# Optimization experiments

Hardware: AMD Instinct MI355X
Metric: run time of the kernel (lower is better)

## Reference

```python
import jax, jax.numpy as jnp
from jax import lax
import numpy as np

D_MODEL = 2048
BATCH = 2
SEQ = 4096
DEPTH = 2
DEC_BATCH = 8
DEC_SEQ = 4
PAST_LEN = 16384
PAGE_SIZE = 128

POOL_WIDTH = D_MODEL // 2
POOL_WINDOWS = (2, 4, 8, 16)
POOL_GROUPS = len(POOL_WINDOWS)
POOL_GROUP_DIM = POOL_WIDTH // POOL_GROUPS
POOL_STATE = max(POOL_WINDOWS) - 1
N_HEADS = 16
HEAD_DIM = 64
N_KV_HEADS = 4
GQA = N_HEADS // N_KV_HEADS
ATT_WIDTH = N_HEADS * HEAD_DIM
KV_WIDTH = N_KV_HEADS * HEAD_DIM
N_KV_ROWS = 4
N_KV_PROJ = 6
BLOCK = 64
TOP_N = 16
WINDOW = 512
Q_BLOCK = 64
N_ATT_GATES = 3
SSM_WIDTH = D_MODEL // 2
SSM_GROUP_DIM = 16
SSM_GROUPS = SSM_WIDTH // SSM_GROUP_DIM
SSM_STATE = 64
DT_MIN = 0.001
DT_MAX = 0.1
N_BRANCH = 3
EPS = 1e-6
NEG = -1e30
FORCE = 1e4
IN_SPLITS = (POOL_WIDTH, POOL_WIDTH, ATT_WIDTH, N_KV_PROJ * KV_WIDTH, N_HEADS * N_ATT_GATES,
             ATT_WIDTH, SSM_WIDTH, SSM_WIDTH, N_BRANCH * D_MODEL)
D_IN = sum(IN_SPLITS)
IN_OFFSETS = tuple(int(v) for v in np.cumsum(IN_SPLITS)[:-1])


def _rmsnorm(x, g):
    x32 = x.astype(jnp.float32)
    y = x32 * lax.rsqrt(jnp.mean(x32 * x32, axis=-1, keepdims=True) + EPS)
    return (y * g.astype(jnp.float32)).astype(x.dtype)


def _pool_mixer(u, prefix, q0, w_pool, pool_scale):
    b, s, _ = u.shape
    ext = jnp.concatenate([prefix.astype(u.dtype), u], axis=1)
    e32 = ext.astype(jnp.float32)
    cs = jnp.cumsum(e32, axis=1)
    cs = jnp.concatenate([jnp.zeros_like(cs[:, :1]), cs], axis=1)
    pos = q0 + jnp.arange(s, dtype=jnp.int32)
    end = POOL_STATE + 1
    means = []
    for gi, w in enumerate(POOL_WINDOWS):
        lo, hi = gi * POOL_GROUP_DIM, (gi + 1) * POOL_GROUP_DIM
        tot = cs[:, end:end + s, lo:hi] - cs[:, end - w:end - w + s, lo:hi]
        cnt = jnp.minimum(pos + 1, w).astype(jnp.float32)
        means.append(tot / cnt[None, :, None])
    diff = jnp.concatenate(means, axis=-1) - e32[:, POOL_STATE:]
    diff = diff.reshape(b, s, POOL_GROUPS, POOL_GROUP_DIM)
    y = jnp.einsum('bsgc,gcd->bsgd', diff, w_pool.astype(jnp.float32)).reshape(b, s, POOL_WIDTH)
    y = y * pool_scale.astype(jnp.float32)
    return y.astype(u.dtype), ext[:, -POOL_STATE:]


def _block_gather(kb, ix):
    return kb[ix]


_gather_bk = jax.vmap(jax.vmap(_block_gather))


def _nsa_mixer(q, kv_new, gate_logits, kv_past, win_prefix, win_pos0, win_keep, pe_cmp, w_phi):
    b, s, _ = q.shape
    f32 = jnp.float32
    t0 = kv_past.shape[1]
    scale = HEAD_DIM ** -0.5
    q = q.reshape(b, s, N_KV_HEADS, GQA, HEAD_DIM)
    kvn = kv_new.reshape(b, s, N_KV_PROJ, N_KV_HEADS, HEAD_DIM)
    full = jnp.concatenate([kv_past.astype(kvn.dtype), kvn[:, :, :N_KV_ROWS]], axis=1)
    t = t0 + s
    nb = -(-t // BLOCK)
    full = jnp.pad(full, ((0, 0), (0, nb * BLOCK - t), (0, 0), (0, 0), (0, 0)))
    blk = full.reshape(b, nb, BLOCK, N_KV_ROWS, N_KV_HEADS, HEAD_DIM)
    kc = jnp.einsum('bnlkd,lde->bnke', blk[:, :, :, 0] + pe_cmp[0][:, None, :], w_phi[0])
    vc = jnp.einsum('bnlkd,lde->bnke', blk[:, :, :, 1] + pe_cmp[1][:, None, :], w_phi[1])
    pos = t0 + jnp.arange(s, dtype=jnp.int32)
    nidx = jnp.arange(nb, dtype=jnp.int32)
    sc = jnp.einsum('bskgd,bnkd->bkgsn', q, kc).astype(f32) * scale
    cvalid = nidx[None, :] < ((pos + 1) // BLOCK)[:, None]
    pc = jax.nn.softmax(jnp.where(cvalid, sc, NEG), axis=-1) * cvalid
    o_cmp = jnp.einsum('bkgsn,bnkd->bskgd', pc.astype(vc.dtype), vc)
    imp = pc.sum(axis=2)
    cur = (pos // BLOCK)[:, None]
    forced = (nidx[None] == 0) | (nidx[None] == cur) | (nidx[None] == cur - 1)
    score = jnp.where(forced, FORCE, jnp.where(nidx[None] < cur, imp, NEG))
    n_sel = min(TOP_N, nb)
    top_val, top_idx = lax.top_k(score, n_sel)
    sel_ok = top_val > NEG / 2
    ks_b = jnp.moveaxis(blk[:, :, :, 2], 3, 1)
    vs_b = jnp.moveaxis(blk[:, :, :, 3], 3, 1)
    kw_full = jnp.concatenate([win_prefix[:, :, 0].astype(kvn.dtype), kvn[:, :, 4]], axis=1)
    vw_full = jnp.concatenate([win_prefix[:, :, 1].astype(kvn.dtype), kvn[:, :, 5]], axis=1)
    lp = win_prefix.shape[1]
    qb = Q_BLOCK if s % Q_BLOCK == 0 else s
    nq = s // qb
    q_blocks = jnp.moveaxis(q.reshape(b, nq, qb, N_KV_HEADS, GQA, HEAD_DIM), 1, 0)
    idx_blocks = jnp.moveaxis(top_idx.reshape(b, N_KV_HEADS, nq, qb, n_sel), 2, 0)
    ok_blocks = jnp.moveaxis(sel_ok.reshape(b, N_KV_HEADS, nq, qb, n_sel), 2, 0)
    pos_blocks = pos.reshape(nq, qb)
    starts = jnp.arange(nq, dtype=jnp.int32) * qb
    coff = jnp.arange(BLOCK, dtype=jnp.int32)
    woff = jnp.arange(lp + qb, dtype=jnp.int32)

    def sparse_block(args):
        qx, ix, ok, pq, st = args
        kg = _gather_bk(ks_b, ix)
        vg = _gather_bk(vs_b, ix)
        ss = jnp.einsum('bqkgd,bkqjcd->bkgqjc', qx, kg).astype(f32) * scale
        kpos = ix[..., None] * BLOCK + coff
        m = ok[..., None] & (kpos <= pq[None, None, :, None, None])
        ss = jnp.where(m[:, :, None], ss, NEG)
        ps = jax.nn.softmax(ss.reshape(ss.shape[:4] + (-1,)), axis=-1).reshape(ss.shape)
        o_sel = jnp.einsum('bkgqjc,bkqjcd->bqkgd', ps.astype(vg.dtype), vg)
        kw = lax.dynamic_slice_in_dim(kw_full, st, lp + qb, axis=1)
        vw = lax.dynamic_slice_in_dim(vw_full, st, lp + qb, axis=1)
        kp = win_pos0 + st + woff
        sw = jnp.einsum('bqkgd,btkd->bkgqt', qx, kw).astype(f32) * scale
        mw = (kp[None] >= 0) & (kp[None] <= pq[:, None]) & (kp[None] > pq[:, None] - WINDOW)
        pw = jax.nn.softmax(jnp.where(mw, sw, NEG), axis=-1)
        o_win = jnp.einsum('bkgqt,btkd->bqkgd', pw.astype(vw.dtype), vw)
        return o_sel, o_win

    o_sel, o_win = lax.map(sparse_block, (q_blocks, idx_blocks, ok_blocks, pos_blocks, starts))
    o_sel = jnp.moveaxis(o_sel, 0, 1).reshape(b, s, N_KV_HEADS, GQA, HEAD_DIM)
    o_win = jnp.moveaxis(o_win, 0, 1).reshape(b, s, N_KV_HEADS, GQA, HEAD_DIM)
    g = jax.nn.sigmoid(gate_logits.astype(f32)).reshape(b, s, N_KV_HEADS, GQA, N_ATT_GATES)
    o = (g[..., 0:1] * o_cmp.astype(f32) + g[..., 1:2] * o_sel.astype(f32)
         + g[..., 2:3] * o_win.astype(f32))
    win_state = jnp.stack([kw_full[:, -win_keep:], vw_full[:, -win_keep:]], axis=2)
    return o.reshape(b, s, ATT_WIDTH).astype(kvn.dtype), kvn[:, :, :N_KV_ROWS], win_state


def _complex_affine_combine(e1, e2):
    a1r, a1i, b1r, b1i = e1
    a2r, a2i, b2r, b2i = e2
    return (a2r * a1r - a2i * a1i, a2r * a1i + a2i * a1r,
            a2r * b1r - a2i * b1i + b2r, a2r * b1i + a2i * b1r + b2i)


def _ssm_mixer(u, h0, lam_re, lam_im, log_step, b_re, b_im, c_re, c_im, d_skip, w_glu):
    b, s, _ = u.shape
    f32 = jnp.float32
    u32 = u.astype(f32).reshape(b, s, SSM_GROUPS, SSM_GROUP_DIM)
    lr, li = lam_re.astype(f32), lam_im.astype(f32)
    dt = jnp.exp(log_step.astype(f32))[:, None]
    mag = jnp.exp(lr * dt)
    ab_re, ab_im = mag * jnp.cos(li * dt), mag * jnp.sin(li * dt)
    den = lr * lr + li * li
    co_re = ((ab_re - 1.0) * lr + ab_im * li) / den
    co_im = (ab_im * lr - (ab_re - 1.0) * li) / den
    br, bi = b_re.astype(f32), b_im.astype(f32)
    bb_re = co_re[..., None] * br - co_im[..., None] * bi
    bb_im = co_re[..., None] * bi + co_im[..., None] * br
    bu_re = jnp.einsum('bsgc,gnc->bsgn', u32, bb_re)
    bu_im = jnp.einsum('bsgc,gnc->bsgn', u32, bb_im)
    h0r, h0i = h0[:, 0].astype(f32), h0[:, 1].astype(f32)
    bu_re = bu_re.at[:, 0].add(ab_re * h0r - ab_im * h0i)
    bu_im = bu_im.at[:, 0].add(ab_re * h0i + ab_im * h0r)
    a_re = jnp.broadcast_to(ab_re, bu_re.shape)
    a_im = jnp.broadcast_to(ab_im, bu_im.shape)
    _, _, hr, hi = lax.associative_scan(_complex_affine_combine, (a_re, a_im, bu_re, bu_im), axis=1)
    y = (jnp.einsum('gcn,bsgn->bsgc', c_re.astype(f32), hr)
         - jnp.einsum('gcn,bsgn->bsgc', c_im.astype(f32), hi))
    y = y.reshape(b, s, SSM_WIDTH) + d_skip.astype(f32) * u.astype(f32)
    z = jax.nn.gelu(y)
    out = z * jax.nn.sigmoid(z @ w_glu.astype(f32))
    new_state = jnp.stack([hr[:, -1], hi[:, -1]], axis=1)
    return out.astype(u.dtype), new_state.astype(h0.dtype)


def _layer(x, kv_past, win_prefix, win_pos0, win_keep, pool_prefix, ssm_h0, lw):
    (g_pre, g_post, w_in, w_pool, pool_scale, pe_cmp, w_phi, lam_re, lam_im, log_step,
     b_re, b_im, c_re, c_im, d_skip, w_glu, w_br_pool, w_br_nsa, w_br_ssm, w_out) = lw
    b, s, _ = x.shape
    q0 = kv_past.shape[1]
    h = _rmsnorm(x, g_pre)
    proj = h @ w_in
    pu, pz, q, kv, ag, az, su, sz, mg = jnp.split(proj, IN_OFFSETS, axis=-1)
    y_pool, pool_state = _pool_mixer(pu, pool_prefix, q0, w_pool, pool_scale)
    y_att, kv_rows, win_state = _nsa_mixer(q, kv, ag, kv_past, win_prefix, win_pos0, win_keep,
                                           pe_cmp, w_phi)
    y_ssm, ssm_state = _ssm_mixer(su, ssm_h0, lam_re, lam_im, log_step, b_re, b_im, c_re, c_im,
                                  d_skip, w_glu)
    br_pool = (y_pool * jax.nn.silu(pz)) @ w_br_pool
    br_att = (y_att * jax.nn.silu(az)) @ w_br_nsa
    br_ssm = (y_ssm * jax.nn.silu(sz)) @ w_br_ssm
    gm = jax.nn.sigmoid(mg.reshape(b, s, N_BRANCH, D_MODEL))
    merged = gm[:, :, 0] * br_pool + gm[:, :, 1] * br_att + gm[:, :, 2] * br_ssm
    out = merged @ w_out
    return x + _rmsnorm(out, g_post), kv_rows, win_state, pool_state, ssm_state


def setup_inputs(seed: int = 0) -> dict:
# ... rest of the reference not shown
```

## Files before the change

### kernel.hip

```cpp
#define MK_PER_PHASE 0
#include <hip/hip_runtime.h>
#include <cstdio>
#include <cstdint>

#ifndef MK_PER_PHASE
#define MK_PER_PHASE 0
#endif

#define LAS __attribute__((address_space(3)))
#define GAS __attribute__((address_space(1)))
typedef unsigned short bf16_t;
typedef short bf16x8 __attribute__((ext_vector_type(8)));
typedef float f32x4 __attribute__((ext_vector_type(4)));
typedef float f32x2 __attribute__((ext_vector_type(2)));
typedef float f32x16 __attribute__((ext_vector_type(16)));
typedef unsigned u32x4 __attribute__((ext_vector_type(4)));
typedef unsigned u32x2 __attribute__((ext_vector_type(2)));
typedef __bf16 bf16x2_t __attribute__((ext_vector_type(2)));

constexpr int DM = 2048, SEQ = 4096, PB = 2, SB = 8, SQ = 4, PAST = 16384;
constexpr int MPT = PB * SEQ;
constexpr int MROWS = MPT + SB * SQ;
constexpr int MPAD = 8448;
constexpr int DIN = 13872, NPROJ = 14080;
// ... 466 lines not shown
#pragma unroll
    for (int j = 0; j < 8; ++j) { const f32x4 gg = gr[64 * j]; u32x2 w; w.x = pk2(v[j].x * rstd * gg.x, v[j].y * rstd * gg.y); w.y = pk2(v[j].z * rstd * gg.z, v[j].w * rstd * gg.w); o8[64 * j] = w; }
}
__device__ __forceinline__ const float* x_row_l0(const Frame& F, int m) {
    const GAS float* s0 = (const GAS float*)FIN(IN_XP); const GAS float* s1 = (const GAS float*)FIN(IN_XS);
    asm volatile("" : "+s"(s0), "+s"(s1));
    return (const float*)(m < MPT ? s0 + (size_t)m * DM : s1 + (size_t)(m - MPT) * DM); }

__device__ __forceinline__ void phase_prologue(Frame& F) {
    LAS float* scr = (LAS float*)(F.lds + F.wave * 16640);
    const int lane = F.lane;
    constexpr int I_WIN = 32 * (NPROJ / 64), I_GLU = 16 * 16, I_BR = 16 * 32, I_OUT = 32 * 32, I_POOL = 4 * 4, I_PHI = 1;
    constexpr int PER_L = I_WIN + I_GLU + 3 * I_BR + I_OUT + 4 * I_POOL + 128 * I_PHI;
    for (int it = F.gw; it < 2 * PER_L; it += F.ngw) {
        const int l = it / PER_L; int r = it % PER_L;
        if (r < I_WIN) { const int kb = r / (NPROJ / 64), nb = r % (NPROJ / 64);
            transpose_item(FIN(IN_WIN) + (size_t)l * DM * DIN, DIN, DM, (bf16_t*)(F.ws + WS_WIN + l * al1m(SZ_WIN)), 64 * kb, 64 * nb, scr, lane, MapWin()); continue; } r -= I_WIN;
        if (r < I_GLU) { const int kb = r / 16, nb = r % 16;
            transpose_item(FIN(IN_WGLU) + (size_t)l * 1024 * 1024, 1024, 1024, (bf16_t*)(F.ws + WS_WGLU + l * al1m(SZ_WGLU)), 64 * kb, 64 * nb, scr, lane, MapId()); continue; } r -= I_GLU;
        if (r < 3 * I_BR) { const int z = r / I_BR, rr = r % I_BR, kb = rr / 32, nb = rr % 32;
            const float* src = FIN(IN_WBRP + z) + (size_t)l * 1024 * 2048;
            transpose_item(src, 2048, 1024, (bf16_t*)(F.ws + WS_WBR + l * al1m(SZ_WBR)) + (size_t)z * 2048 * 1024, 64 * kb, 64 * nb, scr, lane, MapId()); continue; } r -= 3 * I_BR;
        if (r < I_OUT) { const int kb = r / 32, nb = r % 32;
            transpose_item(FIN(IN_WOUT) + (size_t)l * 2048 * 2048, 2048, 2048, (bf16_t*)(F.ws + WS_WOUT + l * al1m(SZ_WOUT)), 64 * kb, 64 * nb, scr, lane, MapId()); continue; } r -= I_OUT;
        if (r < 4 * I_POOL) { const int z = r / I_POOL, rr = r % I_POOL, kb = rr / 4, nb = rr % 4;
            transpose_item(FIN(IN_WPOOL) + ((size_t)l * 4 + z) * 65536, 256, 256, (bf16_t*)(F.ws + WS_WPOOL + l * al1m(SZ_WPOOL)) + (size_t)z * 65536, 64 * kb, 64 * nb, scr, lane, MapId()); continue; } r -= 4 * I_POOL;
        {
            transpose_item(FIN(IN_WPHI) + ((size_t)l * 128 + r) * 4096, 64, 64, (bf16_t*)(F.ws + WS_WPHI + l * al1m(SZ_WPHI)) + (size_t)r * 4096, 0, 0, scr, lane, MapId()); }
    }
    for (int it = F.gw; it < 64; it += F.ngw) {
        const int l = it >> 5, j = (it >> 4) & 1, part = it & 15;
        const float* pe = FIN(IN_PE) + ((size_t)(l * 2 + j) * 64 + part * 4) * 64;
        const float* wp = FIN(IN_WPHI) + ((size_t)(l * 2 + j) * 64 + part * 4) * 4096;
        float s = 0.f;
#pragma unroll 16
        for (int i = 0; i < 256; ++i) s += pe[i] * wp[(size_t)i * 64 + lane];
        ((float*)(F.ws + WS_PEBP + l * al1m(SZ_PEBP)))[(j * 16 + part) * 64 + lane] = s;
    }
    for (int it = F.gw * 64 + lane; it < 2 * 4096; it += F.ngw * 64) {
        const int l = it >> 12, g = (it >> 6) & 63, n = it & 63;
        const double dt = exp_d((double)FIN(IN_LSTEP)[l * 64 + g]);
        const double lr = (double)FIN(IN_LRE)[(l * 64 + g) * 64 + n], li = (double)FIN(IN_LIM)[(l * 64 + g) * 64 + n];
        const double mag = exp_d(lr * dt); double sn, cs; sincos_d(li * dt, sn, cs);
        const double ar = mag * cs, ai = mag * sn, den = lr * lr + li * li;
        const double cr = ((ar - 1.0) * lr + ai * li) / den, ci = (ai * lr - (ar - 1.0) * li) / den;
        double pr = ar, pi = ai;
#pragma unroll
        for (int k = 0; k < 7; ++k) { const double t = pr * pr - pi * pi; pi = 2.0 * pr * pi; pr = t; }
        float* ab = (float*)(F.ws + WS_SAB + l * al1m(SZ_SAB)) + (g * 64 + n) * 4;
        ab[0] = (float)ar; ab[1] = (float)ai; ab[2] = (float)pr; ab[3] = (float)pi;
        float* bb = (float*)(F.ws + WS_SBB + l * al1m(SZ_SBB)) + (size_t)g * 16 * 128;
        const float* bre = FIN(IN_BRE) + ((size_t)(l * 64 + g) * 64 + n) * 16; const float* bim = FIN(IN_BIM) + ((size_t)(l * 64 + g) * 64 + n) * 16;
        unsigned* bb16 = (unsigned*)(F.ws + WS_SBB16 + l * al1m(SZ_SBB16));
        for (int c = 0; c < 16; c += 2) { const double br0 = bre[c], bi0 = bim[c], br1 = bre[c + 1], bi1 = bim[c + 1];
            const float r0 = (float)(cr * br0 - ci * bi0), i0 = (float)(cr * bi0 + ci * br0), r1 = (float)(cr * br1 - ci * bi1), i1 = (float)(cr * bi1 + ci * br1);
            bb[c * 128 + n] = r0; bb[c * 128 + 64 + n] = i0; bb[(c + 1) * 128 + n] = r1; bb[(c + 1) * 128 + 64 + n] = i1;
            bb16[(((g * 2 + 0) * 64 + n) * 16 + c) >> 1] = pk2(r0, r1); bb16[(((g * 2 + 1) * 64 + n) * 16 + c) >> 1] = pk2(i0, i1); }
        bf16_t* cm = (bf16_t*)(F.ws + WS_SCM + l * al1m(SZ_SCM)) + (size_t)g * 16 * 128;
        const float* cre = FIN(IN_CRE) + (size_t)(l * 64 + g) * 16 * 64; const float* cim = FIN(IN_CIM) + (size_t)(l * 64 + g) * 16 * 64;
        for (int c = 0; c < 16; ++c) *(unsigned*)(cm + c * 128 + 2 * n) = pk2(cre[c * 64 + n], -cim[c * 64 + n]);
    }
    bf16_t* H = (bf16_t*)(F.ws + WS_H);
    for (int m = F.gw; m < MROWS; m += F.ngw) rms_row_to_bf16(x_row_l0(F, m), FIN(IN_GPRE), H + (size_t)m * DM, lane);
}

__device__ __forceinline__ void phase_norm(Frame& F, int l) {
    const int lane = F.lane;
    const bf16_t* outb = (const bf16_t*)(F.ws + WS_OUTB);
    float* y0 = (float*)(F.ws + WS_Y0);
    bf16_t* H = (bf16_t*)(F.ws + WS_H);
    for (int r = F.bid; r < MROWS - MPT; r += F.G) {
        const int m = MPT + r, c0 = F.wave * 256 + 4 * lane;
        LAS float* red = (LAS float*)F.lds;
        const float* xrow = l == 0 ? FIN(IN_XS) + (size_t)r * DM : y0 + (size_t)m * DM;
        float* yrow = l == 0 ? y0 + (size_t)m * DM : F.out + O_YS + (size_t)r * DM;
        const f32x4 o = unpack4(*(const u32x2*)(outb + (size_t)m * DM + c0)), x = *(const f32x4*)(xrow + c0), g = *(const f32x4*)(FIN(IN_GPOST) + l * DM + c0);
        float s = wave_sum(o.x * o.x + o.y * o.y + o.z * o.z + o.w * o.w);
        __syncthreads();
        if (lane == 0) red[F.wave] = s;
        __syncthreads();
        s = 0.f;
#pragma unroll
        for (int w2 = 0; w2 < NWAVES; ++w2) s += red[w2];
        const float rstd = 1.f / sqrtf(s * (1.f / DM) + EPS);
        const f32x4 y = x + o * rstd * g;
        *(f32x4*)(yrow + c0) = y;
        if (l == 0) {
            float s2 = wave_sum(y.x * y.x + y.y * y.y + y.z * y.z + y.w * y.w);
            if (lane == 0) red[8 + F.wave] = s2;
            __syncthreads();
            s2 = 0.f;
#pragma unroll
            for (int w2 = 0; w2 < NWAVES; ++w2) s2 += red[8 + w2];
            const float rstd2 = 1.f / sqrtf(s2 * (1.f / DM) + EPS);
            const f32x4 g2 = *(const f32x4*)(FIN(IN_GPRE) + DM + c0);
            *(u32x2*)(H + (size_t)m * DM + c0) = pack4(y * rstd2 * g2);
        }
    }
    for (int m = F.gw; m < MPT; m += F.ngw) {
        const float* xrow = l == 0 ? x_row_l0(F, m) : y0 + (size_t)m * DM;
        float* yrow = l == 0 ? y0 + (size_t)m * DM : (m < MPT ? F.out + O_YP + (size_t)m * DM : F.out + O_YS + (size_t)(m - MPT) * DM);
        const float* gp = FIN(IN_GPOST) + l * DM;
        float v[4][8]; float s = 0.f;
#pragma unroll
        for (int j = 0; j < 4; ++j) { const u32x4 w = *(const u32x4*)(outb + (size_t)m * DM + 8 * (lane + 64 * j)); unpack8(w, v[j]);
#pragma unroll
            for (int e = 0; e < 8; ++e) s += v[j][e] * v[j][e]; }
        const float rstd = 1.f / sqrtf(wave_sum(s) * (1.f / DM) + EPS);
        float s2 = 0.f;
#pragma unroll
        for (int j = 0; j < 4; ++j) { const int c0 = 8 * (lane + 64 * j);
            const f32x4 g0 = *(const f32x4*)(gp + c0), g1 = *(const f32x4*)(gp + c0 + 4), x0 = *(const f32x4*)(xrow + c0), x1 = *(const f32x4*)(xrow + c0 + 4);
            f32x4 y0v, y1v;
#pragma unroll
            for (int e = 0; e < 4; ++e) { y0v[e] = x0[e] + v[j][e] * rstd * g0[e]; y1v[e] = x1[e] + v[j][4 + e] * rstd * g1[e]; v[j][e] = y0v[e]; v[j][4 + e] = y1v[e]; s2 += y0v[e] * y0v[e] + y1v[e] * y1v[e]; }
            *(f32x4*)(yrow + c0) = y0v; *(f32x4*)(yrow + c0 + 4) = y1v; }
        if (l == 0) {
            const float rstd2 = 1.f / sqrtf(wave_sum(s2) * (1.f / DM) + EPS);
            const float* g2 = FIN(IN_GPRE) + DM;
#pragma unroll
            for (int j = 0; j < 4; ++j) { const int c0 = 8 * (lane + 64 * j); const f32x4 g0 = *(const f32x4*)(g2 + c0), g1 = *(const f32x4*)(g2 + c0 + 4);
                f32x4 a, bq;
#pragma unroll
                for (int e = 0; e < 4; ++e) { a[e] = v[j][e] * rstd2 * g0[e]; bq[e] = v[j][4 + e] * rstd2 * g1[e]; }
                *(u32x4*)(H + (size_t)m * DM + c0) = pack8(a, bq); }
        }
    }
}
template <int KP>
__device__ __forceinline__ void skinny_stage(LAS unsigned char* lds, const bf16_t* A, int lda, int tid) {
    constexpr int CH = KP / 8;
#pragma unroll 8
    for (int i = tid; i < 32 * CH; i += NT) { const int r = i / CH, c = i % CH; *(LAS u32x4*)(lds + r * (KP * 2 + 16) + c * 16) = *(const u32x4*)(A + (size_t)r * lda + 8 * c); }
    __syncthreads();
}
template <int KP>
__device__ __forceinline__ void skinny_tile(const LAS unsigned char* lds, const bf16_t* Bt, int ldb, int n0, int kbeg, int klen, int lane, f32x4& d0, f32x4& d1) {
    const int rw = lane & 15, q = lane >> 4;
    const bf16_t* wrow = Bt + (size_t)(n0 + rw) * ldb + 32 * q;
    const LAS unsigned char* a0 = lds + rw * (KP * 2 + 16) + (kbeg + 32 * q) * 2;
    const LAS unsigned char* a1 = a0 + 16 * (KP * 2 + 16);
    d0 = (f32x4){0.f, 0.f, 0.f, 0.f}; d1 = d0;
#pragma unroll 4
    for (int k0 = 0; k0 < klen; k0 += 128) {
        bf16x8 w[4];
#pragma unroll
        for (int s = 0; s < 4; ++s) w[s] = *(const bf16x8*)(wrow + k0 + 8 * s);
#pragma unroll
        for (int s = 0; s < 4; ++s) { const bf16x8 b0 = *(const LAS bf16x8*)(a0 + k0 * 2 + 16 * s), b1 = *(const LAS bf16x8*)(a1 + k0 * 2 + 16 * s);
            d0 = __builtin_amdgcn_mfma_f32_16x16x32_bf16(w[s], b0, d0, 0, 0, 0); d1 = __builtin_amdgcn_mfma_f32_16x16x32_bf16(w[s], b1, d1, 0, 0, 0); }
    }
}

__device__ __forceinline__ void skinny_proj(Frame& F, int l) {
    constexpr int NTASK = NPROJ / 128;
    bf16_t* P = (bf16_t*)(F.ws + WS_P); float* gate = (float*)(F.ws + WS_GATE);
    const bf16_t* W = (const bf16_t*)(F.ws + WS_WIN + l * al1m(SZ_WIN));
    bool staged = false;
    const int ntile = (MPT / 256) * (NPROJ / 256), nlight = (ntile % F.G) ? F.G - (ntile % F.G) : F.G, first = F.G - nlight;
    for (int it = 0; it < 2; ++it) { int task;
        if (F.bid >= first) task = (F.bid - first) + it * nlight; else { if (it) break; task = 2 * nlight + (first - 1 - F.bid); }
        if (task >= NTASK) break;
        if (!staged) { skinny_stage<DM>(F.lds, (const bf16_t*)(F.ws + WS_H) + (size_t)MPT * DM, DM, F.tid); staged = true; }
        const int n0 = task * 128 + F.wave * 16; f32x4 d[2];
        skinny_tile<DM>(F.lds, W, DM, n0, 0, DM, F.lane, d[0], d[1]);
        const int n = n0 + 4 * (F.lane >> 4), pn = n >> 8;
        int mode; if (pn < 4) mode = 0; else if (pn < 8) mode = 1; else if (pn < 12) mode = 5; else if (pn < 16) mode = 3; else if (pn < 18) mode = 0;
        else if (pn < 22) mode = 1; else if (pn < 26) mode = 0; else if (pn < 30) mode = 1; else if (pn < 54) mode = 2; else mode = 4;
#pragma unroll
        for (int tt = 0; tt < 2; ++tt) { const int t = 16 * tt + (F.lane & 15), row = MPT + t; f32x4 v = d[tt];
            if (mode == 4) { const int c = n - C_AG; if (c < 48) {
#pragma unroll
                for (int j = 0; j < 4; ++j) v[j] = sigmoidf_(v[j]);
                *(f32x4*)(gate + (size_t)row * 64 + c) = v; } }
            else {
                if (mode == 3) *(f32x4*)(F.out + O_KVS + ((size_t)l * 32 + t) * 1024 + n - C_CK) = v;
                if (mode == 5) v = v * SM_SCALE_L2E;
                if (mode == 1) {
#pragma unroll
                    for (int j = 0; j < 4; ++j) v[j] = siluf_(v[j]); }
                if (mode == 2) {
#pragma unroll
                    for (int j = 0; j < 4; ++j) v[j] = sigmoidf_(v[j]); }
                *(u32x2*)(P + (size_t)row * NPROJ + n) = pack4(v);
            } }
    }
    __syncthreads();
}
__device__ __forceinline__ void skinny_pool(Frame& F, int l) {
    const bf16_t* P = (const bf16_t*)(F.ws + WS_P); bf16_t* apool = (bf16_t*)(F.ws + WS_ABR);
    const bf16_t* W = (const bf16_t*)(F.ws + WS_WPOOL + l * al1m(SZ_WPOOL)); const float* pscale = FIN(IN_PSCALE) + l * 1024;
    bool staged = false;
    for (int task = F.G - 1 - F.bid; task < 8; task += F.G) {
        if (!staged) { skinny_stage<1024>(F.lds, (const bf16_t*)(F.ws + WS_DIFF) + (size_t)MPT * 1024, 1024, F.tid); staged = true; }
        const int z = task >> 1, n0 = (task & 1) * 128 + F.wave * 16; f32x4 d[2];
        skinny_tile<1024>(F.lds, W + (size_t)z * 65536, 256, n0, z * 256, 256, F.lane, d[0], d[1]);
        const int col = z * 256 + n0 + 4 * (F.lane >> 4);
        const f32x4 ps = *(const f32x4*)(pscale + col);
#pragma unroll
        for (int tt = 0; tt < 2; ++tt) { const int row = MPT + 16 * tt + (F.lane & 15);
            const f32x4 zf = unpack4(*(const u32x2*)(P + (size_t)row * NPROJ + C_PZ + col));
            *(u32x2*)(apool + (size_t)row * 1024 + col) = pack4(d[tt] * ps * zf); }
    }
    __syncthreads();
}
__device__ __forceinline__ void skinny_glu(Frame& F, int l) {
    const bf16_t* P = (const bf16_t*)(F.ws + WS_P); const bf16_t* Z = (const bf16_t*)(F.ws + WS_Z); bf16_t* assm = (bf16_t*)(F.ws + WS_ABR + 2 * SZ_ABR1);
    const bf16_t* W = (const bf16_t*)(F.ws + WS_WGLU + l * al1m(SZ_WGLU));
    bool staged = false;
    for (int task = F.G - 17 - F.bid; task < 8; task += F.G) {
        if (task < 0) continue;
        if (!staged) { skinny_stage<1024>(F.lds, Z + (size_t)MPT * 1024, 1024, F.tid); staged = true; }
        const int n0 = task * 128 + F.wave * 16; f32x4 d[2];
        skinny_tile<1024>(F.lds, W, 1024, n0, 0, 1024, F.lane, d[0], d[1]);
        const int col = n0 + 4 * (F.lane >> 4);
#pragma unroll
        for (int tt = 0; tt < 2; ++tt) { const int row = MPT + 16 * tt + (F.lane & 15);
            const f32x4 zf = unpack4(*(const u32x2*)(Z + (size_t)row * 1024 + col)), sf = unpack4(*(const u32x2*)(P + (size_t)row * NPROJ + C_SZ + col));
            f32x4 v = d[tt];
#pragma unroll
            for (int j = 0; j < 4; ++j) v[j] = zf[j] * sigmoidf_(v[j]) * sf[j];
            *(u32x2*)(assm + (size_t)row * 1024 + col) = pack4(v); }
    }
    __syncthreads();
}
__device__ __forceinline__ void skinny_stage_att(Frame& F) {
    const bf16_t* P = (const bf16_t*)(F.ws + WS_P); const float* so = (const float*)(F.ws + WS_SOACC); const float* gate = (const float*)(F.ws + WS_GATE);
#pragma unroll 2
    for (int i = F.tid; i < 32 * 128; i += NT) { const int r = i >> 7, c = i & 127, head = c >> 3, d0 = (c & 7) * 8, row = MPT + r;
        const int unit = (r >> 2) * 16 + (head >> 2) * 4 + (r & 3);
        const float* sp = so + (size_t)unit * 768 + (head & 3) * 64 + d0; const float* gt = gate + (size_t)row * 64 + head * 3;
        const float g0 = gt[0], g1 = gt[1], g2 = gt[2];
        float zf[8]; unpack8(*(const u32x4*)(P + (size_t)row * NPROJ + C_AZ + head * 64 + d0), zf);
        f32x4 o[2];
#pragma unroll
        for (int h = 0; h < 2; ++h) { const f32x4 a = *(const f32x4*)(sp + 4 * h), b = *(const f32x4*)(sp + 256 + 4 * h), w = *(const f32x4*)(sp + 512 + 4 * h);
#pragma unroll
            for (int j = 0; j < 4; ++j) o[h][j] = (g0 * a[j] + g1 * b[j] + g2 * w[j]) * zf[4 * h + j]; }
        *(LAS u32x4*)(F.lds + r * (1024 * 2 + 16) + c * 16) = pack8(o[0], o[1]); }
    __syncthreads();
}
__device__ __forceinline__ void skinny_branch(Frame& F, int l) {
    const bf16_t* P = (const bf16_t*)(F.ws + WS_P); float* brp = (float*)(F.ws + WS_BRP);
    const bf16_t* W = (const bf16_t*)(F.ws + WS_WBR + l * al1m(SZ_WBR));
    for (int task = F.G - 1 - F.bid; task < 48; task += F.G) {
        const int z = task >> 4, n0 = (task & 15) * 128 + F.wave * 16; f32x4 d[2];
        __syncthreads();
        if (z == 1) skinny_stage_att(F);
        else skinny_stage<1024>(F.lds, (const bf16_t*)(F.ws + WS_ABR) + (size_t)z * MPAD * 1024 + (size_t)MPT * 1024, 1024, F.tid);
        skinny_tile<1024>(F.lds, W + (size_t)z * 2048 * 1024, 1024, n0, 0, 1024, F.lane, d[0], d[1]);
        const int col = n0 + 4 * (F.lane >> 4);
#pragma unroll
        for (int tt = 0; tt < 2; ++tt) { const int t = 16 * tt + (F.lane & 15), row = MPT + t;
            const f32x4 gm = unpack4(*(const u32x2*)(P + (size_t)row * NPROJ + C_MG + z * 2048 + col));
            *(f32x4*)(brp + ((size_t)z * 32 + t) * DM + col) = d[tt] * gm; }
    }
    __syncthreads();
}
__device__ __forceinline__ void skinny_out(Frame& F, int l) {
    const float* brp = (const float*)(F.ws + WS_BRP); bf16_t* outb = (bf16_t*)(F.ws + WS_OUTB);
    const bf16_t* W = (const bf16_t*)(F.ws + WS_WOUT + l * al1m(SZ_WOUT));
    bool staged = false;
    for (int task = F.G - 1 - F.bid; task < 64; task += F.G) {
        if (!staged) {
#pragma unroll 4
            for (int i = F.tid; i < 32 * (DM / 4); i += NT) { const int r = i / (DM / 4), c = i % (DM / 4);
                const f32x4 s = *(const f32x4*)(brp + (size_t)r * DM + 4 * c) + *(const f32x4*)(brp + (size_t)(32 + r) * DM + 4 * c) + *(const f32x4*)(brp + (size_t)(64 + r) * DM + 4 * c);
                *(LAS u32x2*)(F.lds + r * (DM * 2 + 16) + c * 8) = pack4(s); }
            __syncthreads(); staged = true; }
        const int tile = F.wave & 1, kq = F.wave >> 1, n0 = task * 32 + tile * 16; f32x4 d[2];
        skinny_tile<DM>(F.lds, W + kq * 512, DM, n0, kq * 512, 512, F.lane, d[0], d[1]);
        __syncthreads();
        LAS f32x4* red = (LAS f32x4*)F.lds;
        red[(F.wave * 2 + 0) * 64 + F.lane] = d[0]; red[(F.wave * 2 + 1) * 64 + F.lane] = d[1];
        staged = false;
        __syncthreads();
        if (kq == 0) {
#pragma unroll
            for (int tt = 0; tt < 2; ++tt) { f32x4 a = d[tt];
#pragma unroll
                for (int k2 = 1; k2 < 4; ++k2) a += red[((2 * k2 + tile) * 2 + tt) * 64 + F.lane];
                *(u32x2*)(outb + (size_t)(MPT + 16 * tt + (F.lane & 15)) * DM + n0 + 4 * (F.lane >> 4)) = pack4(a); } }
        __syncthreads();
    }
    __syncthreads();
}
__device__ __forceinline__ int keypos(int key) { return (key & ~12) | ((key & 4) << 1) | ((key & 8) >> 1); }

template <int W>
__device__ __forceinline__ void pool_diff_load(const bf16_t* P, const float* spool, int m, int c0, f32x4 (&v)[W]) {
    if (m < MPT) {
        const int s = m & (SEQ - 1);
#pragma unroll
        for (int j = 0; j < W; ++j) v[j] = (j <= s) ? unpack4(*(const u32x2*)(P + (size_t)(m - j) * NPROJ + C_PU + c0)) : (f32x4){0.f, 0.f, 0.f, 0.f};
    } else {
        const int b = (m - MPT) >> 2, i = (m - MPT) & 3;
#pragma unroll
        for (int j = 0; j < W; ++j) { const int idx = 15 + i - j;
            v[j] = (idx >= 15) ? unpack4(*(const u32x2*)(P + (size_t)(MPT + b * 4 + idx - 15) * NPROJ + C_PU + c0)) : *(const f32x4*)(spool + ((size_t)b * 15 + idx) * 1024 + c0); }
    }
}
template <int W>
__device__ __forceinline__ void pool_diff_store(bf16_t* D, int m, int c0, const f32x4 (&v)[W]) {
    int cnt = W; if (m < MPT) { const int s = m & (SEQ - 1); cnt = (s + 1 < W) ? s + 1 : W; }
    f32x4 sum = v[0];
#pragma unroll
    for (int j = 1; j < W; ++j) sum += v[j];
    *(u32x2*)(D + (size_t)m * 1024 + c0) = pack4(sum * (1.f / (float)cnt) - v[0]);
}
__device__ __forceinline__ void s2_pool_diff(Frame& F, int l) {
    const bf16_t* P = (const bf16_t*)(F.ws + WS_P); bf16_t* D = (bf16_t*)(F.ws + WS_DIFF);
    const float* spool = FIN(IN_SPOOL) + (size_t)l * SB * 15 * 1024;
    const int c0 = 4 * F.lane;
    for (int m = F.gw; m < MROWS; m += F.ngw) {
        f32x4 v2[2], v4[4], v8[8], v16[16];
        pool_diff_load<2>(P, spool, m, c0, v2); pool_diff_load<4>(P, spool, m, 256 + c0, v4); pool_diff_load<8>(P, spool, m, 512 + c0, v8); pool_diff_load<16>(P, spool, m, 768 + c0, v16);
        pool_diff_store<2>(D, m, c0, v2); pool_diff_store<4>(D, m, 256 + c0, v4); pool_diff_store<8>(D, m, 512 + c0, v8); pool_diff_store<16>(D, m, 768 + c0, v16);
    }
}

__device__ __forceinline__ void store8f(float* dst, const u32x4& x) { float f[8]; unpack8(x, f); *(f32x4*)dst = (f32x4){f[0], f[1], f[2], f[3]}; *(f32x4*)(dst + 4) = (f32x4){f[4], f[5], f[6], f[7]}; }

__device__ __forceinline__ void s2_state_outputs(Frame& F, int l) {
    const bf16_t* P = (const bf16_t*)(F.ws + WS_P);
    const int gt = F.gw * 64 + F.lane, ngt = F.ngw * 64;
    for (int it = gt; it < PB * 15 * 128; it += ngt) { const int c0 = (it & 127) * 8, r = (it >> 7) % 15, b = (it >> 7) / 15;
        store8f(F.out + O_POOLP + (((size_t)l * PB + b) * 15 + r) * 1024 + c0, *(const u32x4*)(P + (size_t)(b * SEQ + SEQ - 15 + r) * NPROJ + C_PU + c0)); }
    for (int it = gt; it < SB * 15 * 128; it += ngt) { const int c0 = (it & 127) * 8, r = (it >> 7) % 15, b = (it >> 7) / 15, e = 4 + r;
        float* dst = F.out + O_POOLS + (((size_t)l * SB + b) * 15 + r) * 1024 + c0;
        if (e < 15) { const float* sp = FIN(IN_SPOOL) + (((size_t)l * SB + b) * 15 + e) * 1024 + c0; *(f32x4*)dst = *(const f32x4*)sp; *(f32x4*)(dst + 4) = *(const f32x4*)(sp + 4); }
        else store8f(dst, *(const u32x4*)(P + (size_t)(MPT + b * 4 + e - 15) * NPROJ + C_PU + c0)); }
    for (int it = gt; it < PB * 512 * 64; it += ngt) { const int c0 = (it & 63) * 8, r = (it >> 6) & 511, b = it >> 15;
        store8f(F.out + O_WINP + (((size_t)l * PB + b) * 512 + r) * 512 + c0, *(const u32x4*)(P + (size_t)(b * SEQ + SEQ - 512 + r) * NPROJ + C_WK + c0)); }
    for (int it = gt; it < SB * 512 * 64; it += ngt) { const int c0 = (it & 63) * 8, r = (it >> 6) & 511, b = it >> 15;
        float* dst = F.out + O_WINS + (((size_t)l * SB + b) * 512 + r) * 512 + c0;
        if (r < 508) { const float* sp = FIN(IN_SWIN) + (((size_t)l * SB + b) * 512 + r + 4) * 512 + c0; *(f32x4*)dst = *(const f32x4*)sp; *(f32x4*)(dst + 4) = *(const f32x4*)(sp + 4); }
        else store8f(dst, *(const u32x4*)(P + (size_t)(MPT + b * 4 + r - 508) * NPROJ + C_WK + c0)); }
}

__device__ __forceinline__ void s2_vt_images(Frame& F) {
    const bf16_t* P = (const bf16_t*)(F.ws + WS_P);
    for (int it = F.gw; it < 2 * PB * 4 * 64; it += F.ngw) {
        const int which = it >> 9, b = (it >> 8) & 1, kvh = (it >> 6) & 3, blk = it & 63;
        const bf16_t* src = P + (size_t)(b * SEQ + blk * 64 + F.lane) * NPROJ + (which ? C_WK : C_SK) + kvh * 64;
        bf16_t* img = (bf16_t*)(F.ws + (which ? WS_KTWIN : WS_KTSEL)) + (size_t)((b * 4 + kvh) * 64 + blk) * 4096 + F.lane * 8;
        u32x4 v[8];
#pragma unroll
        for (int j = 0; j < 8; ++j) v[j] = *(const u32x4*)(src + 8 * j);
#pragma unroll
        for (int j = 0; j < 8; ++j) *(u32x4*)(img + j * 512) = v[j];
    }
    for (int it = F.gw; it < 2 * PB * 4 * 64; it += F.ngw) {
        const int which = it >> 9, b = (it >> 8) & 1, kvh = (it >> 6) & 3, blk = it & 63;
        const bf16_t* src = P + (size_t)(b * SEQ + blk * 64 + F.lane) * NPROJ + (which ? C_WV : C_SV) + kvh * 64;
        const int pos = keypos(F.lane);
        bf16_t* img = (bf16_t*)(F.ws + (which ? WS_VTWIN : WS_VTSEL)) + (size_t)((b * 4 + kvh) * 64 + blk) * 4096 + (pos >> 3) * 512 + (pos & 7);
        u32x4 v[8];
#pragma unroll
        for (int j = 0; j < 8; ++j) v[j] = *(const u32x4*)(src + 8 * j);
#pragma unroll
        for (int j = 0; j < 8; ++j) {
            img[(8 * j + 0) * 8] = (bf16_t)(v[j].x & 0xffffu); img[(8 * j + 1) * 8] = (bf16_t)(v[j].x >> 16);
            img[(8 * j + 2) * 8] = (bf16_t)(v[j].y & 0xffffu); img[(8 * j + 3) * 8] = (bf16_t)(v[j].y >> 16);
            img[(8 * j + 4) * 8] = (bf16_t)(v[j].z & 0xffffu); img[(8 * j + 5) * 8] = (bf16_t)(v[j].z >> 16);
            img[(8 * j + 6) * 8] = (bf16_t)(v[j].w & 0xffffu); img[(8 * j + 7) * 8] = (bf16_t)(v[j].w >> 16); }
    }
}

template <bool SAMPLE>
__device__ __forceinline__ void compress_unit(Frame& F, int l, int unit) {
    const int lane = F.lane, w = F.wave, col = lane & 15, q = lane >> 4, nl = col >> 2, k = col & 3;
    const int b = SAMPLE ? unit >> 5 : unit >> 3, n0 = SAMPLE ? (unit & 31) * 8 : (unit & 7) * 8;
    const bf16_t* wphi = (const bf16_t*)(F.ws + WS_WPHI + l * al1m(SZ_WPHI));
    const bf16_t* P = (const bf16_t*)(F.ws + WS_P);
    const float* cache = FIN(IN_CACHE); const int* pt = (const int*)FIN(IN_PT);
    f32x4 acc[2][2][4];
#pragma unroll
    for (int j = 0; j < 2; ++j)
#pragma unroll
        for (int nt = 0; nt < 2; ++nt)
#pragma unroll
            for (int et = 0; et < 4; ++et) acc[j][nt][et] = (f32x4){0.f, 0.f, 0.f, 0.f};
    size_t xoff[2];
#pragma unroll
    for (int nt = 0; nt < 2; ++nt) { const int blk = n0 + 4 * nt + nl;
        if (SAMPLE) { const int page = pt[b * 128 + (blk >> 1)]; xoff[nt] = ((((size_t)l * NPOOL + page) * 128 + (blk & 1) * 64) * 4) * 256 + k * 64 + 8 * q; }
        else xoff[nt] = (size_t)(b * SEQ + blk * 64) * NPROJ + C_CK + k * 64 + 8 * q; }
    bf16x8 ra[2][2][4];
    f32x4 rx[2][2][2][2];
#define CMP_LOAD(J, LPOS) do { _Pragma("unroll") for (int dc = 0; dc < 2; ++dc) { \
        _Pragma("unroll") for (int et = 0; et < 4; ++et) ra[J][dc][et] = *(const bf16x8*)(wphi + ((size_t)((J) * 64 + (LPOS)) * 64 + 16 * et + col) * 64 + 32 * dc + 8 * q); \
        _Pragma("unroll") for (int nt = 0; nt < 2; ++nt) { \
            if (SAMPLE) { const float* s_ = cache + xoff[nt] + ((size_t)(LPOS) * 4 + (J)) * 256 + 32 * dc; rx[J][dc][nt][0] = __builtin_nontemporal_load((const f32x4*)s_); rx[J][dc][nt][1] = __builtin_nontemporal_load((const f32x4*)(s_ + 4)); } \
            else rx[J][dc][nt][0] = __builtin_bit_cast(f32x4, *(const bf16x8*)(P + xoff[nt] + (size_t)(LPOS) * NPROJ + (J) * 256 + 32 * dc)); } } } while (0)
#define CMP_MMA(J) do { _Pragma("unroll") for (int dc = 0; dc < 2; ++dc) _Pragma("unroll") for (int nt = 0; nt < 2; ++nt) { \
        const bf16x8 bx_ = SAMPLE ? __builtin_bit_cast(bf16x8, pack8(rx[J][dc][nt][0], rx[J][dc][nt][1])) : __builtin_bit_cast(bf16x8, rx[J][dc][nt][0]); \
        _Pragma("unroll") for (int et = 0; et < 4; ++et) acc[J][nt][et] = __builtin_amdgcn_mfma_f32_16x16x32_bf16(ra[J][dc][et], bx_, acc[J][nt][et], 0, 0, 0); } } while (0)
    CMP_LOAD(0, w * 8);
#pragma unroll 1
    for (int li = 0; li < 8; ++li) { const int lpos = w * 8 + li;
        CMP_LOAD(1, lpos); __builtin_amdgcn_sched_barrier(0);
        CMP_MMA(0); __builtin_amdgcn_sched_barrier(0);
        if (li < 7) CMP_LOAD(0, lpos + 1);
        __builtin_amdgcn_sched_barrier(0);
        CMP_MMA(1); __builtin_amdgcn_sched_barrier(0);
    }
#undef CMP_LOAD
#undef CMP_MMA
// ... 778 lines not shown
```

Measured before the change: 2.281 ms.

## Split-K skinny projection and branch GEMMs across waves to spread work over more blocks

The decode-side branch projection goes from 48 tasks of 128 columns to 192 tasks of 32 columns. Each task splits K four ways across waves and reduces the partial sums through LDS. The input projection's light blocks now handle their leftover tail with the same split-K 32-column tiles instead of one full 128-column task each. Both changes aim to spread the small-M GEMMs over more workgroups and shorten the critical path. The cost is extra LDS reductions and barriers, plus restaging the input for every task.

```diff
diff --git a/kernel.hip b/kernel.hip
--- a/kernel.hip
+++ b/kernel.hip
@@ -642,38 +642,59 @@
     }
 }
 
+__device__ __forceinline__ void skinny_proj_epi(Frame& F, int l, int n0, const f32x4 (&d)[2]) {
+    bf16_t* P = (bf16_t*)(F.ws + WS_P); float* gate = (float*)(F.ws + WS_GATE);
+    const int n = n0 + 4 * (F.lane >> 4), pn = n >> 8;
+    int mode; if (pn < 4) mode = 0; else if (pn < 8) mode = 1; else if (pn < 12) mode = 5; else if (pn < 16) mode = 3; else if (pn < 18) mode = 0;
+    else if (pn < 22) mode = 1; else if (pn < 26) mode = 0; else if (pn < 30) mode = 1; else if (pn < 54) mode = 2; else mode = 4;
+#pragma unroll
+    for (int tt = 0; tt < 2; ++tt) { const int t = 16 * tt + (F.lane & 15), row = MPT + t; f32x4 v = d[tt];
+        if (mode == 4) { const int c = n - C_AG; if (c < 48) {
+#pragma unroll
+            for (int j = 0; j < 4; ++j) v[j] = sigmoidf_(v[j]);
+            *(f32x4*)(gate + (size_t)row * 64 + c) = v; } }
+        else {
+            if (mode == 3) *(f32x4*)(F.out + O_KVS + ((size_t)l * 32 + t) * 1024 + n - C_CK) = v;
+            if (mode == 5) v = v * SM_SCALE_L2E;
+            if (mode == 1) {
+#pragma unroll
+                for (int j = 0; j < 4; ++j) v[j] = siluf_(v[j]); }
+            if (mode == 2) {
+#pragma unroll
+                for (int j = 0; j < 4; ++j) v[j] = sigmoidf_(v[j]); }
+            *(u32x2*)(P + (size_t)row * NPROJ + n) = pack4(v);
+        } }
+}
 __device__ __forceinline__ void skinny_proj(Frame& F, int l) {
     constexpr int NTASK = NPROJ / 128;
-    bf16_t* P = (bf16_t*)(F.ws + WS_P); float* gate = (float*)(F.ws + WS_GATE);
     const bf16_t* W = (const bf16_t*)(F.ws + WS_WIN + l * al1m(SZ_WIN));
-    bool staged = false;
     const int ntile = (MPT / 256) * (NPROJ / 256), nlight = (ntile % F.G) ? F.G - (ntile % F.G) : F.G, first = F.G - nlight;
-    for (int it = 0; it < 2; ++it) { int task;
-        if (F.bid >= first) task = (F.bid - first) + it * nlight; else { if (it) break; task = 2 * nlight + (first - 1 - F.bid); }
-        if (task >= NTASK) break;
-        if (!staged) { skinny_stage<DM>(F.lds, (const bf16_t*)(F.ws + WS_H) + (size_t)MPT * DM, DM, F.tid); staged = true; }
-        const int n0 = task * 128 + F.wave * 16; f32x4 d[2];
-        skinny_tile<DM>(F.lds, W, DM, n0, 0, DM, F.lane, d[0], d[1]);
-        const int n = n0 + 4 * (F.lane >> 4), pn = n >> 8;
-        int mode; if (pn < 4) mode = 0; else if (pn < 8) mode = 1; else if (pn < 12) mode = 5; else if (pn < 16) mode = 3; else if (pn < 18) mode = 0;
-        else if (pn < 22) mode = 1; else if (pn < 26) mode = 0; else if (pn < 30) mode = 1; else if (pn < 54) mode = 2; else mode = 4;
-#pragma unroll
-        for (int tt = 0; tt < 2; ++tt) { const int t = 16 * tt + (F.lane & 15), row = MPT + t; f32x4 v = d[tt];
-            if (mode == 4) { const int c = n - C_AG; if (c < 48) {
-#pragma unroll
-                for (int j = 0; j < 4; ++j) v[j] = sigmoidf_(v[j]);
-                *(f32x4*)(gate + (size_t)row * 64 + c) = v; } }
-            else {
-                if (mode == 3) *(f32x4*)(F.out + O_KVS + ((size_t)l * 32 + t) * 1024 + n - C_CK) = v;
-                if (mode == 5) v = v * SM_SCALE_L2E;
-                if (mode == 1) {
-#pragma unroll
-                    for (int j = 0; j < 4; ++j) v[j] = siluf_(v[j]); }
-                if (mode == 2) {
-#pragma unroll
-                    for (int j = 0; j < 4; ++j) v[j] = sigmoidf_(v[j]); }
-                *(u32x2*)(P + (size_t)row * NPROJ + n) = pack4(v);
-            } }
+    if (F.bid >= first) {
+        bool staged = false;
+        const int nit = first ? 2 : (NTASK + nlight - 1) / nlight;
+        for (int it = 0; it < nit; ++it) { const int task = (F.bid - first) + it * nlight;
+            if (task >= NTASK) break;
+            if (!staged) { skinny_stage<DM>(F.lds, (const bf16_t*)(F.ws + WS_H) + (size_t)MPT * DM, DM, F.tid); staged = true; }
+            const int n0 = task * 128 + F.wave * 16; f32x4 d[2];
+            skinny_tile<DM>(F.lds, W, DM, n0, 0, DM, F.lane, d[0], d[1]);
+            skinny_proj_epi(F, l, n0, d); }
+    } else {
+        for (int qt = first - 1 - F.bid; qt < (NTASK - 2 * nlight) * 4; qt += first) {
+            __syncthreads();
+            skinny_stage<DM>(F.lds, (const bf16_t*)(F.ws + WS_H) + (size_t)MPT * DM, DM, F.tid);
+            const int tile = F.wave & 1, kq = F.wave >> 1, n0 = 2 * nlight * 128 + qt * 32 + tile * 16; f32x4 d[2];
+            skinny_tile<DM>(F.lds, W + kq * 512, DM, n0, kq * 512, 512, F.lane, d[0], d[1]);
+            __syncthreads();
+            LAS f32x4* red = (LAS f32x4*)F.lds;
+            red[(F.wave * 2 + 0) * 64 + F.lane] = d[0]; red[(F.wave * 2 + 1) * 64 + F.lane] = d[1];
+            __syncthreads();
+            if (kq == 0) {
+#pragma unroll
+                for (int tt = 0; tt < 2; ++tt)
+#pragma unroll
+                    for (int k2 = 1; k2 < 4; ++k2) d[tt] += red[((2 * k2 + tile) * 2 + tt) * 64 + F.lane];
+                skinny_proj_epi(F, l, n0, d); }
+        }
     }
     __syncthreads();
 }
@@ -733,17 +754,23 @@
 __device__ __forceinline__ void skinny_branch(Frame& F, int l) {
     const bf16_t* P = (const bf16_t*)(F.ws + WS_P); float* brp = (float*)(F.ws + WS_BRP);
     const bf16_t* W = (const bf16_t*)(F.ws + WS_WBR + l * al1m(SZ_WBR));
-    for (int task = F.G - 1 - F.bid; task < 48; task += F.G) {
-        const int z = task >> 4, n0 = (task & 15) * 128 + F.wave * 16; f32x4 d[2];
+    for (int task = F.G - 1 - F.bid; task < 192; task += F.G) {
+        const int z = task >> 6, tile = F.wave & 1, kq = F.wave >> 1, n0 = (task & 63) * 32 + tile * 16; f32x4 d[2];
         __syncthreads();
         if (z == 1) skinny_stage_att(F);
         else skinny_stage<1024>(F.lds, (const bf16_t*)(F.ws + WS_ABR) + (size_t)z * MPAD * 1024 + (size_t)MPT * 1024, 1024, F.tid);
-        skinny_tile<1024>(F.lds, W + (size_t)z * 2048 * 1024, 1024, n0, 0, 1024, F.lane, d[0], d[1]);
-        const int col = n0 + 4 * (F.lane >> 4);
-#pragma unroll
-        for (int tt = 0; tt < 2; ++tt) { const int t = 16 * tt + (F.lane & 15), row = MPT + t;
-            const f32x4 gm = unpack4(*(const u32x2*)(P + (size_t)row * NPROJ + C_MG + z * 2048 + col));
-            *(f32x4*)(brp + ((size_t)z * 32 + t) * DM + col) = d[tt] * gm; }
+        skinny_tile<1024>(F.lds, W + (size_t)z * 2048 * 1024 + kq * 256, 1024, n0, kq * 256, 256, F.lane, d[0], d[1]);
+        __syncthreads();
+        LAS f32x4* red = (LAS f32x4*)F.lds;
+        red[(F.wave * 2 + 0) * 64 + F.lane] = d[0]; red[(F.wave * 2 + 1) * 64 + F.lane] = d[1];
+        __syncthreads();
+        if (kq == 0) { const int col = n0 + 4 * (F.lane >> 4);
+#pragma unroll
+            for (int tt = 0; tt < 2; ++tt) { const int t = 16 * tt + (F.lane & 15), row = MPT + t; f32x4 a = d[tt];
+#pragma unroll
+                for (int k2 = 1; k2 < 4; ++k2) a += red[((2 * k2 + tile) * 2 + tt) * 64 + F.lane];
+                const f32x4 gm = unpack4(*(const u32x2*)(P + (size_t)row * NPROJ + C_MG + z * 2048 + col));
+                *(f32x4*)(brp + ((size_t)z * 32 + t) * DM + col) = a * gm; } }
     }
     __syncthreads();
 }
```

Measured after the change: 2.246 ms. Within noise of the previous version (-1.5%).
